# Optimization experiments

Hardware: AMD Instinct MI355X
Metric: run time of the kernel (lower is better)

The kernel has to match this reference:

```python
"""Hybrid post-norm (DeepNorm) decoder layer with two parallel, gate-merged token mixers.

Input  x: (BATCH, SEQ, D_MODEL) float32, the residual stream.
Output  : (BATCH, SEQ, D_MODEL).

Each layer computes:
  proj = x @ W_in, one combined projection whose columns are partitioned into
         HGRN2 [q | f | i | g], attention [q | k | v], branch gates [gate_A | gate_B]
  y_A  = HGRN2 gated linear recurrence with state expansion (chunkwise, causal) @ W_A
  y_B  = sliding-window (128) GQA with rotary and learned per-head sinks (banded blocks) @ W_B
  x    = LN(alpha * x + (sigmoid(gate_A) * y_A + sigmoid(gate_B) * y_B) @ W_out)
  x    = LN(alpha * x + relu(x @ W1)^2 @ W2)
"""
import jax, jax.numpy as jnp
from jax import lax

D_MODEL = 2048
BATCH = 1
SEQ = 8192
DEPTH = 1

HG_HEADS = 8
HG_HEAD_DIM = 128
HG_WIDTH = HG_HEADS * HG_HEAD_DIM
HG_CHUNK = 64
ATT_HEADS = 16
ATT_KV_HEADS = 4
ATT_HEAD_DIM = 64
ATT_GROUP = ATT_HEADS // ATT_KV_HEADS
ATT_WIDTH = ATT_HEADS * ATT_HEAD_DIM
KV_WIDTH = ATT_KV_HEADS * ATT_HEAD_DIM
WINDOW = 128
ATT_BLOCK = 128
ROPE_THETA = 10000.0
D_FF = 4 * D_MODEL
ALPHA = (2 * DEPTH) ** 0.25
BETA = (8 * DEPTH) ** -0.25
LN_EPS = 1e-5
RMS_EPS = 1e-6

SPLIT_SIZES = (HG_WIDTH, HG_WIDTH, HG_WIDTH, HG_WIDTH,
               ATT_WIDTH, KV_WIDTH, KV_WIDTH,
               D_MODEL, D_MODEL)
D_IN = sum(SPLIT_SIZES)


def _split_points():
    pts, acc = [], 0
    for s in SPLIT_SIZES[:-1]:
        acc += s
        pts.append(acc)
    return pts


def layer_norm(x, gain, bias):
    xf = x.astype(jnp.float32)
    mu = jnp.mean(xf, axis=-1, keepdims=True)
    var = jnp.mean(jnp.square(xf - mu), axis=-1, keepdims=True)
    y = (xf - mu) * lax.rsqrt(var + LN_EPS) * gain.astype(jnp.float32) + bias.astype(jnp.float32)
    return y.astype(x.dtype)


def hgrn2_mixer(q, f_logit, i, g, lb, norm_gain):
    """q, f_logit, i, g: (B, S, HG_WIDTH); lb: (HG_WIDTH,) lower bound; returns (B, S, HG_WIDTH)."""
    B, S, _ = q.shape
    f32 = jnp.float32
    lb = lb.astype(f32)
    f = lb + (1.0 - lb) * jax.nn.sigmoid(f_logit.astype(f32))
    log_f = jnp.log(f)
    k = 1.0 - f
    qf = jax.nn.silu(q.astype(f32))
    nc = S // HG_CHUNK

    def to_chunks(t):
        return t.reshape(B, nc, HG_CHUNK, HG_HEADS, HG_HEAD_DIM).transpose(1, 0, 3, 2, 4)

    qc, kc, vc, lc = to_chunks(qf), to_chunks(k), to_chunks(i.astype(f32)), to_chunks(log_f)
    causal = jnp.tril(jnp.ones((HG_CHUNK, HG_CHUNK), dtype=bool))[:, :, None]

    def step(state, inp):
        q_, k_, v_, l_ = inp
        b = jnp.cumsum(l_, axis=2)
        o_inter = jnp.einsum('bhtk,bhkv->bhtv', q_ * jnp.exp(b), state)
        diff = b[:, :, :, None, :] - b[:, :, None, :, :]
        decay = jnp.exp(jnp.where(causal, diff, -jnp.inf))
        scores = jnp.einsum('bhtk,bhtsk,bhsk->bhts', q_, decay, k_)
        o = o_inter + jnp.einsum('bhts,bhsv->bhtv', scores, v_)
        b_last = b[:, :, -1:, :]
        k_dec = k_ * jnp.exp(b_last - b)
        state = jnp.exp(b_last[:, :, 0, :])[..., None] * state + jnp.einsum('bhsk,bhsv->bhkv', k_dec, v_)
        return state, o

    state0 = jnp.zeros((B, HG_HEADS, HG_HEAD_DIM, HG_HEAD_DIM), f32)
    _, oc = lax.scan(step, state0, (qc, kc, vc, lc))
    o = oc.transpose(1, 0, 3, 2, 4).reshape(B, S, HG_HEADS, HG_HEAD_DIM)
    o = o * lax.rsqrt(jnp.mean(jnp.square(o), axis=-1, keepdims=True) + RMS_EPS)
    o = o.reshape(B, S, HG_WIDTH) * norm_gain.astype(f32)
    o = o * jax.nn.silu(g.astype(f32))
    return o.astype(q.dtype)


def rope(t, pos):
    """t: (B,S,H,D); rotary over the full head dim (half-split pairing)."""
    half = t.shape[-1] // 2
    inv = ROPE_THETA ** (-jnp.arange(half, dtype=jnp.float32) / half)
    ang = pos.astype(jnp.float32)[:, None] * inv[None, :]
    cos = jnp.cos(ang)[None, :, None, :]
    sin = jnp.sin(ang)[None, :, None, :]
    tf = t.astype(jnp.float32)
    t1, t2 = tf[..., :half], tf[..., half:]
    return jnp.concatenate([t1 * cos - t2 * sin, t2 * cos + t1 * sin], axis=-1).astype(t.dtype)


def swa_sink_attention(q, k, v, sinks):
    """q: (B,S,Hq,D); k, v: (B,S,Hkv,D); sinks: (Hq,). Causal window of WINDOW keys."""
    B, S = q.shape[:2]
    f32 = jnp.float32
    nb = S // ATT_BLOCK
    qb = q.reshape(B, nb, ATT_BLOCK, ATT_KV_HEADS, ATT_GROUP, ATT_HEAD_DIM).astype(f32)

    def with_prev(t):
        tb = t.reshape(B, nb, ATT_BLOCK, ATT_KV_HEADS, ATT_HEAD_DIM).astype(f32)
        prev = jnp.pad(tb, ((0, 0), (1, 0), (0, 0), (0, 0), (0, 0)))[:, :-1]
        return jnp.concatenate([prev, tb], axis=2)

    kb, vb = with_prev(k), with_prev(v)
    scale = ATT_HEAD_DIM ** -0.5
    scores = jnp.einsum('bnqkgd,bnskd->bnkgqs', qb, kb) * scale
    qi = jnp.arange(ATT_BLOCK)[:, None] + ATT_BLOCK
    si = jnp.arange(2 * ATT_BLOCK)[None, :]
    rel = qi - si
    band = (rel >= 0) & (rel < WINDOW)
    key_pos = jnp.arange(nb)[:, None] * ATT_BLOCK - ATT_BLOCK + si
    valid = band[None] & (key_pos >= 0)[:, None, :]
    scores = jnp.where(valid[None, :, None, None], scores, -jnp.inf)
    sink = sinks.astype(f32).reshape(ATT_KV_HEADS, ATT_GROUP)[None, None, :, :, None, None]
    m = jnp.maximum(jnp.max(scores, axis=-1, keepdims=True), sink)
    p = jnp.exp(scores - m)
    probs = p / (jnp.sum(p, axis=-1, keepdims=True) + jnp.exp(sink - m))
    out = jnp.einsum('bnkgqs,bnskd->bnqkgd', probs, vb)
    return out.reshape(B, S, ATT_WIDTH).astype(q.dtype)


def setup_inputs(seed: int = 0) -> dict:
    key = jax.random.key(seed)
    ks = jax.random.split(key, 16)
    f32 = jnp.float32
    x = jax.random.normal(ks[0], (BATCH, SEQ, D_MODEL), f32)
    w_in = jax.random.normal(ks[1], (DEPTH, D_MODEL, D_IN), f32) * D_MODEL ** -0.5
    hg_lb_logits = jax.random.normal(ks[2], (DEPTH + 1, HG_WIDTH), f32) * 0.5
    hg_norm_gain = 1.0 + 0.02 * jax.random.normal(ks[3], (DEPTH, HG_WIDTH), f32)
    attn_sinks = jax.random.normal(ks[4], (DEPTH, ATT_HEADS), f32)
    w_branch_a = jax.random.normal(ks[5], (DEPTH, HG_WIDTH, D_MODEL), f32) * (HG_WIDTH ** -0.5) * BETA
    w_branch_b = jax.random.normal(ks[6], (DEPTH, ATT_WIDTH, D_MODEL), f32) * (ATT_WIDTH ** -0.5) * BETA
    w_out = jax.random.normal(ks[7], (DEPTH, D_MODEL, D_MODEL), f32) * (D_MODEL ** -0.5) * BETA
    ln1_gain = 1.0 + 0.02 * jax.random.normal(ks[8], (DEPTH, D_MODEL), f32)
    ln1_bias = 0.02 * jax.random.normal(ks[9], (DEPTH, D_MODEL), f32)
    w_ff1 = jax.random.normal(ks[10], (DEPTH, D_MODEL, D_FF), f32) * (D_MODEL ** -0.5) * BETA
    w_ff2 = jax.random.normal(ks[11], (DEPTH, D_FF, D_MODEL), f32) * (D_FF ** -0.5) * BETA
    ln2_gain = 1.0 + 0.02 * jax.random.normal(ks[12], (DEPTH, D_MODEL), f32)
    ln2_bias = 0.02 * jax.random.normal(ks[13], (DEPTH, D_MODEL), f32)
    return {"x": x, "w_in": w_in, "hg_lb_logits": hg_lb_logits, "hg_norm_gain": hg_norm_gain,
            "attn_sinks": attn_sinks, "w_branch_a": w_branch_a, "w_branch_b": w_branch_b,
            "w_out": w_out, "ln1_gain": ln1_gain, "ln1_bias": ln1_bias, "w_ff1": w_ff1,
            "w_ff2": w_ff2, "ln2_gain": ln2_gain, "ln2_bias": ln2_bias}


def reference(x, w_in, hg_lb_logits, hg_norm_gain, attn_sinks, w_branch_a, w_branch_b,
              w_out, ln1_gain, ln1_bias, w_ff1, w_ff2, ln2_gain, ln2_bias):
    B, S, _ = x.shape
    pos = jnp.arange(S)
    lb_all = jnp.cumsum(jax.nn.softmax(hg_lb_logits.astype(jnp.float32), axis=0), axis=0)
    splits = _split_points()
    for l in range(DEPTH):
        proj = x @ w_in[l]
        hq, hf, hi, hg, aq, ak, av, ga, gb = jnp.split(proj, splits, axis=-1)
        y_a = hgrn2_mixer(hq, hf, hi, hg, lb_all[l], hg_norm_gain[l]) @ w_branch_a[l]
        q = rope(aq.reshape(B, S, ATT_HEADS, ATT_HEAD_DIM), pos)
        k = rope(ak.reshape(B, S, ATT_KV_HEADS, ATT_HEAD_DIM), pos)
        v = av.reshape(B, S, ATT_KV_HEADS, ATT_HEAD_DIM)
        y_b = swa_sink_attention(q, k, v, attn_sinks[l]) @ w_branch_b[l]
        mixed = jax.nn.sigmoid(ga) * y_a + jax.nn.sigmoid(gb) * y_b
        x = layer_norm(ALPHA * x + mixed @ w_out[l], ln1_gain[l], ln1_bias[l])
        h = jnp.square(jax.nn.relu(x @ w_ff1[l])) @ w_ff2[l]
        x = layer_norm(ALPHA * x + h, ln2_gain[l], ln2_bias[l])
    return x
```

## Files before the change

### kernel.hip

```cpp
#include <hip/hip_runtime.h>
#include <hip/hip_cooperative_groups.h>
#include <cstdio>
#include <cstdint>
namespace cg = cooperative_groups;

constexpr int SEQ = 8192, DM = 2048, DIN = 9728, DFF = 8192;
constexpr float ALPHA = 1.189207115002721f;
constexpr float LOG2E = 1.4426950408889634f;
constexpr size_t MiB = 1ull << 20;
constexpr size_t WS_CTL = 0, WS_ROPE = 1 * MiB, WS_DTOT = 3 * MiB;
constexpr size_t WS_WIN = 4 * MiB, WS_XB = 42 * MiB;
constexpr size_t WS_WAB = 4 * MiB, WS_WOUT = 12 * MiB;
constexpr size_t WS_L = 20 * MiB, WS_SINIT = 36 * MiB;
constexpr size_t WS_W1 = 20 * MiB, WS_W2 = 52 * MiB;
constexpr size_t WS_SGA = 84 * MiB, WS_X1B = 84 * MiB;
constexpr size_t WS_SGB = 116 * MiB, WS_OAB = 148 * MiB, WS_LF = 180 * MiB, WS_AQ = 212 * MiB;
constexpr size_t WS_H1 = 116 * MiB;
constexpr size_t WS_QH = 244 * MiB, WS_HV = 260 * MiB, WS_MIX = 244 * MiB, WS_GS = 276 * MiB, WS_AK = 292 * MiB, WS_AV = 296 * MiB;
constexpr size_t WS_END = 300 * MiB;
namespace pg8 {
#define PG8_LAS __attribute__((address_space(3)))
typedef unsigned short bf16_t;
typedef short bf16x8 __attribute__((ext_vector_type(8)));
typedef float f32x4 __attribute__((ext_vector_type(4)));
// ... 117 lines not shown
                        const f32x4 o1 = (t1 * cs - t2 * sn) * rs, o2 = (t2 * cs + t1 * sn) * rs;
                        const int hc = cb + bj * HALF + (wc >> 1) * 64 + i0;
                        u32x2 w1, w2; w1.x = cvt_pk_bf16(o1[0], o1[1]); w1.y = cvt_pk_bf16(o1[2], o1[3]); w2.x = cvt_pk_bf16(o2[0], o2[1]); w2.y = cvt_pk_bf16(o2[2], o2[3]);
                        *(u32x2*)(dst + (size_t)row * ld + hc) = w1; *(u32x2*)(dst + (size_t)row * ld + hc + 32) = w2; } }
        } else {
            const float* src = (mode == 2) ? x : out;
#pragma unroll
            for (int ai = 0; ai < 2; ++ai)
#pragma unroll
                for (int m = 0; m < 4; ++m) { const int row = row0 + ai * HALF + m * 16;
#pragma unroll
                    for (int bj = 0; bj < 2; ++bj) { const size_t off = (size_t)row * DM + pn * 256 + ct0 + bj * HALF;
                        const f32x4 s0 = *(const f32x4*)(src + off), s1 = *(const f32x4*)(src + off + 4);
                        *(f32x4*)(out + off) = s0 * ALPHA + acc[ai][bj][m][0]; *(f32x4*)(out + off + 4) = s1 * ALPHA + acc[ai][bj][m][1]; } }
        }
    }
};
template <class Epi, class Sched, bool ALIGN_EPI = false, bool SP2 = false>
__device__ __forceinline__ void gemm_phase(PG8_LAS unsigned char* lds, const Gemm g, const Sched& S, const Epi& E) {
    const int tid = threadIdx.x, wid = __builtin_amdgcn_readfirstlane(tid >> 6), lane = tid & 63, wr = wid >> 2, wc = wid & 3, fr = lane & 15, fq = lane >> 4;
    const int K = g.K, nt = K / BK;
    unsigned voffA[2], voffB[2];
#pragma unroll
    for (int i = 0; i < 2; ++i) { int R, C; stage_rc(tid * 16 + i * 8192, R, C); const int Rb = Epi::PERM ? ((R & ~31) + perm32(R & 31)) : R;
        voffA[i] = (unsigned)(R * K + C) * 2u; voffB[i] = (unsigned)(Rb * K + C) * 2u; }
    const size_t kstep = (size_t)(BK * 2);
    const size_t hstep = (size_t)HALF * K * 2;
    const size_t tstep = 2 * hstep;
    const unsigned ldsw = (unsigned)wid * 1024u;
    const int aoff = lds_byte(wr * 64 + fr, fq * 8), boff = lds_byte(wc * 32 + fr, fq * 8);
#define PG8_SA(b, h) (((b) * 2 + (h)) * HTB)
#define PG8_SB(b, h) ((4 + (b) * 2 + (h)) * HTB)
#define PG8_STAGE(bufoff, gbase, voff) do { _Pragma("unroll") for (int _i = 0; _i < 2; ++_i) \
        __builtin_amdgcn_global_load_lds((const unsigned*)((const char*)(gbase) + (voff)[_i]), (PG8_LAS unsigned*)(lds + (bufoff) + ldsw + _i * 8192), 16, 0, 0); } while (0)
#define PG8_LDA(dst, b, h) do { _Pragma("unroll") for (int m = 0; m < 4; ++m) _Pragma("unroll") for (int k = 0; k < 2; ++k) dst[m][k] = *(const PG8_LAS bf16x8*)(lds + PG8_SA(b, h) + aoff + m * 2048 + k * 1024); } while (0)
#define PG8_LDB(dst, b, h) do { _Pragma("unroll") for (int n = 0; n < 2; ++n) _Pragma("unroll") for (int k = 0; k < 2; ++k) dst[n][k] = *(const PG8_LAS bf16x8*)(lds + PG8_SB(b, h) + boff + n * 2048 + k * 1024); } while (0)
#define PG8_MMA(ai, bj, At, Bt) do { __builtin_amdgcn_s_setprio(1); _Pragma("unroll") for (int m = 0; m < 4; ++m) _Pragma("unroll") for (int n = 0; n < 2; ++n) _Pragma("unroll") for (int k = 0; k < 2; ++k) \
        acc[ai][bj][m][n] = __builtin_amdgcn_mfma_f32_16x16x32_bf16(Bt[n][k], At[m][k], acc[ai][bj][m][n], 0, 0, 0); __builtin_amdgcn_s_setprio(0); } while (0)
#define PG8_WAIT_V(n) asm volatile("s_waitcnt vmcnt(" #n ")" ::: "memory")
#define PG8_WAIT_L(n) asm volatile("s_waitcnt lgkmcnt(" #n ")" ::: "memory")
#define PG8_BAR __builtin_amdgcn_s_barrier()
#define PG8_SCHED __builtin_amdgcn_sched_barrier(0)
    Unit cur, nxt; int ui = 0;
    if (!S.next(0, cur)) return;
    f32x4 acc[2][2][4][2];
#pragma unroll
    for (int a = 0; a < 2; ++a)
#pragma unroll
        for (int b = 0; b < 2; ++b)
#pragma unroll
            for (int m = 0; m < 4; ++m)
#pragma unroll
                for (int n = 0; n < 2; ++n) acc[a][b][m][n] = (f32x4){0.f, 0.f, 0.f, 0.f};
    bf16x8 At[4][2], B0[2][2], B1[2][2];
    const char* cA = (const char*)g.A + (size_t)cur.pm * tstep; const char* cB = (const char*)g.Bt + (size_t)cur.pn * tstep;
    S.a_ready(cur);
    if constexpr (SP2) {
        PG8_STAGE(PG8_SB(0, 0), cB, voffB); PG8_STAGE(PG8_SB(0, 1), cB + hstep, voffB); PG8_STAGE(PG8_SA(0, 0), cA, voffA); PG8_STAGE(PG8_SA(0, 1), cA + hstep, voffA);
        if (wr == 1) PG8_BAR;
        PG8_WAIT_V(2); PG8_BAR;
        PG8_STAGE(PG8_SB(1, 0), cB + kstep, voffB); PG8_STAGE(PG8_SA(1, 0), cA + kstep, voffA); PG8_STAGE(PG8_SB(1, 1), cB + hstep + kstep, voffB);
        PG8_WAIT_V(6); PG8_BAR;
    } else {
        PG8_STAGE(PG8_SB(0, 0), cB, voffB); PG8_STAGE(PG8_SA(0, 0), cA, voffA); PG8_STAGE(PG8_SB(0, 1), cB + hstep, voffB); PG8_STAGE(PG8_SA(0, 1), cA + hstep, voffA);
        if (wr == 1) PG8_BAR;
        PG8_WAIT_V(4); PG8_BAR;
        PG8_STAGE(PG8_SB(1, 0), cB + kstep, voffB); PG8_STAGE(PG8_SA(1, 0), cA + kstep, voffA); PG8_STAGE(PG8_SB(1, 1), cB + hstep + kstep, voffB);
        PG8_WAIT_V(6); PG8_BAR;
    }
    for (;;) {
        const bool has_next = S.next(ui + 1, nxt);
        const char* nA = has_next ? (const char*)g.A + (size_t)nxt.pm * tstep : cA; const char* nB = has_next ? (const char*)g.Bt + (size_t)nxt.pn * tstep : cB;
        for (int t = 0; t < nt; t += 2) {
            if (E.mode == 1 && t == (nt >> 1)) E.mid(acc, cur, wr, wc, fr, fq);
            const bool last = (t == nt - 2);
            const char* a1 = cA + (size_t)(t + 1) * kstep;
            const char* a2 = last ? nA : cA + (size_t)(t + 2) * kstep; const char* b2 = last ? nB : cB + (size_t)(t + 2) * kstep;
            const char* a3 = a2 + kstep; const char* b3 = b2 + kstep;
            if (last && has_next) S.a_ready(nxt);
            if constexpr (SP2) {
            PG8_LDB(B0, 0, 0); PG8_LDB(B1, 0, 1); PG8_SCHED; PG8_LDA(At, 0, 0); PG8_STAGE(PG8_SA(1, 1), a1 + hstep, voffA);
            PG8_WAIT_V(8); PG8_WAIT_L(0); PG8_BAR; PG8_MMA(0, 0, At, B0); PG8_MMA(0, 1, At, B1); PG8_BAR; PG8_SCHED;
            PG8_LDA(At, 0, 1); PG8_STAGE(PG8_SB(0, 0), b2, voffB); PG8_STAGE(PG8_SB(0, 1), b2 + hstep, voffB); PG8_STAGE(PG8_SA(0, 0), a2, voffA);
            PG8_WAIT_V(8); PG8_WAIT_L(0); PG8_BAR; PG8_MMA(1, 0, At, B0); PG8_MMA(1, 1, At, B1); PG8_BAR; PG8_SCHED;
            PG8_LDB(B0, 1, 0); PG8_LDB(B1, 1, 1); PG8_SCHED; PG8_LDA(At, 1, 0); PG8_STAGE(PG8_SA(0, 1), a2 + hstep, voffA);
            PG8_WAIT_V(8); PG8_WAIT_L(0); PG8_BAR; PG8_MMA(0, 0, At, B0); PG8_MMA(0, 1, At, B1); PG8_BAR; PG8_SCHED;
            PG8_LDA(At, 1, 1); PG8_STAGE(PG8_SB(1, 0), b3, voffB); PG8_STAGE(PG8_SB(1, 1), b3 + hstep, voffB); PG8_STAGE(PG8_SA(1, 0), a3, voffA);
            PG8_WAIT_V(8); PG8_WAIT_L(0); PG8_BAR; PG8_MMA(1, 0, At, B0); PG8_MMA(1, 1, At, B1); PG8_BAR; PG8_SCHED;
            } else {
            PG8_LDB(B0, 0, 0); PG8_SCHED; PG8_LDA(At, 0, 0); PG8_STAGE(PG8_SA(1, 1), a1 + hstep, voffA);
            PG8_WAIT_L(8); PG8_BAR; PG8_WAIT_L(0); PG8_MMA(0, 0, At, B0); PG8_BAR; PG8_SCHED;
            PG8_LDB(B1, 0, 1); PG8_STAGE(PG8_SB(0, 0), b2, voffB);
            PG8_BAR; PG8_WAIT_L(0); PG8_MMA(0, 1, At, B1); PG8_BAR;
            PG8_LDA(At, 0, 1); PG8_STAGE(PG8_SA(0, 0), a2, voffA);
            PG8_BAR; PG8_WAIT_L(0); PG8_MMA(1, 0, At, B0); PG8_BAR; PG8_SCHED;
            PG8_STAGE(PG8_SB(0, 1), b2 + hstep, voffB);
            PG8_WAIT_V(6); PG8_BAR; PG8_MMA(1, 1, At, B1); PG8_BAR;
            PG8_LDB(B0, 1, 0); PG8_SCHED; PG8_LDA(At, 1, 0); PG8_STAGE(PG8_SA(0, 1), a2 + hstep, voffA);
            PG8_WAIT_L(8); PG8_BAR; PG8_WAIT_L(0); PG8_MMA(0, 0, At, B0); PG8_BAR; PG8_SCHED;
            PG8_LDB(B1, 1, 1); PG8_STAGE(PG8_SB(1, 0), b3, voffB);
            PG8_BAR; PG8_WAIT_L(0); PG8_MMA(0, 1, At, B1); PG8_BAR;
            PG8_LDA(At, 1, 1); PG8_STAGE(PG8_SA(1, 0), a3, voffA);
            PG8_BAR; PG8_WAIT_L(0); PG8_MMA(1, 0, At, B0); PG8_BAR; PG8_SCHED;
            PG8_STAGE(PG8_SB(1, 1), b3 + hstep, voffB);
            PG8_WAIT_V(6); PG8_BAR; PG8_MMA(1, 1, At, B1); PG8_BAR;
            }
        }
        if constexpr (ALIGN_EPI) { if (wr == 0) PG8_BAR; }
        if constexpr (!Epi::AFTER_DRAIN) { E(acc, cur, wr, wc, fr, fq); S.done(cur); }
        if (!has_next) break;
#pragma unroll
        for (int a = 0; a < 2; ++a)
#pragma unroll
            for (int b = 0; b < 2; ++b)
#pragma unroll
                for (int m = 0; m < 4; ++m)
#pragma unroll
                    for (int n = 0; n < 2; ++n) acc[a][b][m][n] = (f32x4){0.f, 0.f, 0.f, 0.f};
        cur = nxt; cA = nA; cB = nB; ++ui;
        if constexpr (ALIGN_EPI) { if (wr == 1) PG8_BAR; }
    }
    PG8_WAIT_V(0);
    if constexpr (!ALIGN_EPI) { if (wr == 0) PG8_BAR; }
    PG8_BAR;
    if constexpr (Epi::AFTER_DRAIN) { E.fused(acc, cur, wr, wc, fr, fq, lds, wid, lane); S.done(cur); }
#undef PG8_SA
#undef PG8_SB
#undef PG8_STAGE
#undef PG8_LDA
#undef PG8_LDB
#undef PG8_MMA
#undef PG8_WAIT_V
#undef PG8_WAIT_L
#undef PG8_BAR
#undef PG8_SCHED
}
}

#define LAS __attribute__((address_space(3)))
typedef unsigned short bf16;
typedef unsigned v4u __attribute__((ext_vector_type(4)));
typedef unsigned v2u __attribute__((ext_vector_type(2)));
typedef float f32x4 __attribute__((ext_vector_type(4)));
typedef float f32x16 __attribute__((ext_vector_type(16)));
typedef short s16x4 __attribute__((ext_vector_type(4)));
typedef short s16x8 __attribute__((ext_vector_type(8)));
constexpr int NWAVES = 8, NTHR = 512;
constexpr int RING_BYTES = 131072, LDS_BYTES = 147456;
#define LDS_WAIT() asm volatile("s_waitcnt lgkmcnt(0)" ::: "memory")
__device__ __forceinline__ unsigned f2bf(float f) { unsigned u = __builtin_bit_cast(unsigned, f); return (u + 0x7fffu + ((u >> 16) & 1u)) >> 16; }
__device__ __forceinline__ unsigned pk2(float lo, float hi) { return f2bf(lo) | (f2bf(hi) << 16); }
__device__ __forceinline__ float bf2f(unsigned short h) { return __uint_as_float((unsigned)h << 16); }

struct Frame { LAS unsigned char* lds; int tid, lane, wave, G, vcu; unsigned char* ws; };

__device__ __forceinline__ int rope_rowmap(int n) {
    if (n < 4096 || n >= 5376) return n;
    const int d = n & 63, nn = d >> 5, w = (d >> 4) & 1, fq = (d >> 2) & 3, j = d & 3;
    return (n & ~63) + 32 * w + 8 * fq + 4 * nn + j;
}
__device__ __forceinline__ void transpose_item(const float* W, int N, bf16* WT, int ldd, int koff, bool rmap, LAS float* scr, int item, int lane) {
    const int nblk = N / 32, kb = item / nblk, nb = item % nblk, k0 = 64 * kb, n0 = 32 * nb;
#pragma unroll 8
    for (int i = 0; i < 32; ++i) { const int kk = 2 * i + (lane >> 5); scr[kk * 33 + (lane & 31)] = W[(size_t)(k0 + kk) * N + n0 + (lane & 31)]; }
    LDS_WAIT(); asm volatile("" ::: "memory");
    const int c = lane & 7;
#pragma unroll
    for (int j = 0; j < 4; ++j) { const int n = (lane >> 3) + 8 * j; const LAS float* s = scr + (8 * c) * 33 + n;
        v4u o; o.x = pk2(s[0 * 33], s[1 * 33]); o.y = pk2(s[2 * 33], s[3 * 33]); o.z = pk2(s[4 * 33], s[5 * 33]); o.w = pk2(s[6 * 33], s[7 * 33]);
        const int drow = rmap ? rope_rowmap(n0 + n) : (n0 + n);
        *(v4u*)(WT + (size_t)drow * ldd + koff + k0 + 8 * c) = o; }
    LDS_WAIT(); asm volatile("" ::: "memory");
}
__device__ __forceinline__ void transpose_weight(Frame& F, const float* W, int K, int N, bf16* WT, int ldd, int koff, bool rmap) {
    LAS float* scr = (LAS float*)(F.lds + F.wave * 16384);
    const int gw = F.vcu * NWAVES + F.wave, NGW = F.G * NWAVES, nitems = (K / 64) * (N / 32);
    for (int it = gw; it < nitems; it += NGW) transpose_item(W, N, WT, ldd, koff, rmap, scr, it, F.lane);
}
__device__ __forceinline__ float wave_sum(float v) {
#pragma unroll
    for (int o = 1; o < 64; o <<= 1) v += __shfl_xor(v, o);
    return v;
}
__device__ __forceinline__ void ln_phase(Frame& F, float* io, const float* gain, const float* bias, bf16* xb) {
    const int gw = F.vcu * NWAVES + F.wave, NGW = F.G * NWAVES;
    for (int r = gw; r < SEQ; r += NGW) {
        f32x4* p = (f32x4*)(io + (size_t)r * DM) + F.lane;
        f32x4 v[8]; float s = 0.f;
#pragma unroll
        for (int j = 0; j < 8; ++j) { v[j] = p[64 * j]; s += (v[j].x + v[j].y) + (v[j].z + v[j].w); }
        const float mean = wave_sum(s) * (1.f / DM); float s2 = 0.f;
#pragma unroll
        for (int j = 0; j < 8; ++j) { v[j] = v[j] - mean; s2 += (v[j].x * v[j].x + v[j].y * v[j].y) + (v[j].z * v[j].z + v[j].w * v[j].w); }
        const float rstd = 1.f / sqrtf(wave_sum(s2) * (1.f / DM) + 1e-5f);
#pragma unroll
        for (int j = 0; j < 8; ++j) { const f32x4 g = ((const f32x4*)gain)[64 * j + F.lane], b = ((const f32x4*)bias)[64 * j + F.lane];
            const f32x4 o = v[j] * rstd * g + b; p[64 * j] = o;
            if (xb) { v2u w; w.x = pk2(o.x, o.y); w.y = pk2(o.z, o.w); ((v2u*)(xb + (size_t)r * DM))[64 * j + F.lane] = w; } }
    }
}

constexpr int HL_QT = 0, HL_KT = 17408, HL_KH = 34816, HL_DV = 51200, HL_VT = 53248, HL_OS = 70656, HL_RED = 104448;
template <bool OUT> __device__ __forceinline__ void hgrn_unit(Frame& F, int u, const float* gain) {
    const int j = u >> 3, h = u & 7, tid = F.tid, lane = F.lane, w = F.wave, I = tid >> 7, k = tid & 127, dvl = lane & 15, q4 = lane >> 4;
    const float* lf = (const float*)(F.ws + WS_LF); const bf16* qh = (const bf16*)(F.ws + WS_QH); const bf16* hv = (const bf16*)(F.ws + WS_HV); const bf16* gs = (const bf16*)(F.ws + WS_GS);
    bf16* oab = (bf16*)(F.ws + WS_OAB);
    LAS bf16* Qt = (LAS bf16*)(F.lds + HL_QT); LAS bf16* Kt = (LAS bf16*)(F.lds + HL_KT); LAS bf16* KH = (LAS bf16*)(F.lds + HL_KH);
    LAS float* DV = (LAS float*)(F.lds + HL_DV); LAS bf16* VT = (LAS bf16*)(F.lds + HL_VT); LAS float* OS = (LAS float*)(F.lds + HL_OS); LAS float* RED = (LAS float*)(F.lds + HL_RED);
    f32x4 S[8];
    if (OUT) { const f32x4* sp = (const f32x4*)(F.ws + WS_SINIT) + (size_t)u * 4096 + w * 512 + lane;
#pragma unroll
        for (int j8 = 0; j8 < 8; ++j8) S[j8] = sp[j8 * 64]; }
    else {
#pragma unroll
        for (int j8 = 0; j8 < 8; ++j8) S[j8] = (f32x4){0.f, 0.f, 0.f, 0.f}; }
    float btot = 0.f;
    for (int ms = 0; ms < 4; ++ms) {
        const int t0 = 256 * j + 64 * ms;
        {
            const float* lfp = lf + (size_t)(t0 + 16 * I) * 1024 + h * 128 + k;
            float lv[16], b[16], kk[16];
#pragma unroll
            for (int i = 0; i < 16; ++i) lv[i] = lfp[(size_t)i * 1024];
            float qv[16];
            if (OUT) { const bf16* qp = qh + (size_t)(t0 + 16 * I) * 1024 + h * 128 + k;
#pragma unroll
                for (int i = 0; i < 16; ++i) qv[i] = bf2f(qp[(size_t)i * 1024]); }
            float run = 0.f;
#pragma unroll
            for (int i = 0; i < 16; ++i) { kk[i] = 1.0f - __expf(lv[i]); run += lv[i]; b[i] = run; }
            btot += run;
            unsigned pw[8];
#pragma unroll
            for (int i = 0; i < 8; ++i) pw[i] = pk2(kk[2 * i] * __expf(run - b[2 * i]), kk[2 * i + 1] * __expf(run - b[2 * i + 1]));
            LAS v4u* khp = (LAS v4u*)(KH + (I * 128 + k) * 16);
            khp[0] = (v4u){pw[0], pw[1], pw[2], pw[3]}; khp[1] = (v4u){pw[4], pw[5], pw[6], pw[7]};
            DV[I * 128 + k] = __expf(run);
            if (OUT) {
#pragma unroll
                for (int i = 0; i < 16; ++i) { Qt[(16 * I + i) * 136 + k] = (bf16)f2bf(qv[i] * __expf(b[i])); Kt[(16 * I + i) * 136 + k] = (bf16)f2bf(kk[i] * __expf(fminf(-b[i], 80.f))); } }
#pragma unroll
            for (int c = 0; c < 2; ++c) { const int ch = tid + 512 * c, tok = ch >> 4, dv0 = (ch & 15) * 8;
                const v4u vv = *(const v4u*)(hv + (size_t)(t0 + tok) * 1024 + h * 128 + dv0);
                VT[(dv0 + 0) * 68 + tok] = (bf16)(vv.x & 0xffffu); VT[(dv0 + 1) * 68 + tok] = (bf16)(vv.x >> 16);
                VT[(dv0 + 2) * 68 + tok] = (bf16)(vv.y & 0xffffu); VT[(dv0 + 3) * 68 + tok] = (bf16)(vv.y >> 16);
                VT[(dv0 + 4) * 68 + tok] = (bf16)(vv.z & 0xffffu); VT[(dv0 + 5) * 68 + tok] = (bf16)(vv.z >> 16);
                VT[(dv0 + 6) * 68 + tok] = (bf16)(vv.w & 0xffffu); VT[(dv0 + 7) * 68 + tok] = (bf16)(vv.w >> 16); }
        }
        __syncthreads();
#pragma unroll 1
        for (int I2 = 0; I2 < 4; ++I2) {
            const s16x4 vfrag = *(const LAS s16x4*)(VT + (16 * w + dvl) * 68 + 16 * I2 + 4 * q4);
            if (OUT) {
                f32x4 o = (f32x4){0.f, 0.f, 0.f, 0.f};
#pragma unroll
                for (int j8 = 0; j8 < 8; ++j8) { const s16x4 qf = *(const LAS s16x4*)(Qt + (16 * I2 + dvl) * 136 + 16 * j8 + 4 * q4);
                    v2u sw; sw.x = pk2(S[j8][0], S[j8][1]); sw.y = pk2(S[j8][2], S[j8][3]);
                    o = __builtin_amdgcn_mfma_f32_16x16x16bf16_1k(qf, __builtin_bit_cast(s16x4, sw), o, 0, 0, 0); }
                f32x4 sc = (f32x4){0.f, 0.f, 0.f, 0.f};
#pragma unroll
                for (int jj = 0; jj < 4; ++jj) { const s16x8 kf = *(const LAS s16x8*)(Kt + (16 * I2 + dvl) * 136 + 32 * jj + 8 * q4), qf8 = *(const LAS s16x8*)(Qt + (16 * I2 + dvl) * 136 + 32 * jj + 8 * q4);
                    sc = __builtin_amdgcn_mfma_f32_16x16x32_bf16(kf, qf8, sc, 0, 0, 0); }
#pragma unroll
                for (int r = 0; r < 4; ++r) if (4 * q4 + r > dvl) sc[r] = 0.f;
                v2u pwv; pwv.x = pk2(sc[0], sc[1]); pwv.y = pk2(sc[2], sc[3]);
                o = __builtin_amdgcn_mfma_f32_16x16x16bf16_1k(__builtin_bit_cast(s16x4, pwv), vfrag, o, 0, 0, 0);
#pragma unroll
                for (int r = 0; r < 4; ++r) OS[(16 * I2 + 4 * q4 + r) * 132 + 16 * w + dvl] = o[r];
            }
#pragma unroll
            for (int j8 = 0; j8 < 8; ++j8) { const f32x4 dsc = *(const LAS f32x4*)(DV + I2 * 128 + 16 * j8 + 4 * q4);
                const s16x4 af = *(const LAS s16x4*)(KH + (I2 * 128 + 16 * j8 + dvl) * 16 + 4 * q4);
                S[j8] = __builtin_amdgcn_mfma_f32_16x16x16bf16_1k(af, vfrag, S[j8] * dsc, 0, 0, 0); }
        }
        __syncthreads();
        if (OUT) {
            const int t = tid >> 3, seg = tid & 7; float ov[16]; float ss = 0.f;
#pragma unroll
            for (int e = 0; e < 16; e += 4) { const f32x4 x4 = *(const LAS f32x4*)(OS + t * 132 + 16 * seg + e); ov[e] = x4.x; ov[e + 1] = x4.y; ov[e + 2] = x4.z; ov[e + 3] = x4.w; ss += (x4.x * x4.x + x4.y * x4.y) + (x4.z * x4.z + x4.w * x4.w); }
            ss += __shfl_xor(ss, 1); ss += __shfl_xor(ss, 2); ss += __shfl_xor(ss, 4);
            const float rsn = 1.0f / sqrtf(ss * (1.0f / 128.0f) + 1e-6f);
            const int cg0 = h * 128 + 16 * seg;
            const v4u g0 = *(const v4u*)(gs + (size_t)(t0 + t) * 1024 + cg0), g1 = *(const v4u*)(gs + (size_t)(t0 + t) * 1024 + cg0 + 8);
            const unsigned gw[8] = {g0.x, g0.y, g0.z, g0.w, g1.x, g1.y, g1.z, g1.w};
            unsigned ow[8];
#pragma unroll
            for (int e = 0; e < 8; ++e) { const float a = ov[2 * e] * rsn * gain[cg0 + 2 * e] * __uint_as_float(gw[e] << 16), bb = ov[2 * e + 1] * rsn * gain[cg0 + 2 * e + 1] * __uint_as_float(gw[e] & 0xffff0000u); ow[e] = pk2(a, bb); }
            v4u* op = (v4u*)(oab + (size_t)(t0 + t) * 2048 + cg0);
            op[0] = (v4u){ow[0], ow[1], ow[2], ow[3]}; op[1] = (v4u){ow[4], ow[5], ow[6], ow[7]};
        }
    }
    if (!OUT) {
        f32x4* lp = (f32x4*)(F.ws + WS_L) + (size_t)u * 4096 + w * 512 + lane;
#pragma unroll
        for (int j8 = 0; j8 < 8; ++j8) lp[j8 * 64] = S[j8];
        RED[I * 128 + k] = btot;
        __syncthreads();
        if (tid < 128) ((float*)(F.ws + WS_DTOT))[u * 128 + tid] = __expf((RED[tid] + RED[128 + tid]) + (RED[256 + tid] + RED[384 + tid]));
        __syncthreads();
    }
}
__device__ __forceinline__ void hgrn_scan(Frame& F) {
    const int idx = F.vcu * NTHR + F.tid; if (idx >= 8 * 4096) return;
    const int h = idx >> 12, e = idx & 4095, ln = e & 63, j8 = (e >> 6) & 7, dk0 = 16 * j8 + 4 * (ln >> 4);
    const f32x4* L = (const f32x4*)(F.ws + WS_L); f32x4* SI = (f32x4*)(F.ws + WS_SINIT); const float* DT = (const float*)(F.ws + WS_DTOT);
    f32x4 S = (f32x4){0.f, 0.f, 0.f, 0.f};
#pragma unroll 1
    for (int jb = 0; jb < 32; jb += 8) {
        f32x4 l[8], d[8];
#pragma unroll
        for (int i = 0; i < 8; ++i) { const int u = (jb + i) * 8 + h; l[i] = L[(size_t)u * 4096 + e]; d[i] = *(const f32x4*)(DT + u * 128 + dk0); }
#pragma unroll
        for (int i = 0; i < 8; ++i) { const int u = (jb + i) * 8 + h; SI[(size_t)u * 4096 + e] = S; S = S * d[i] + l[i]; }
    }
}

constexpr int AL_K = 0, AL_VT = 36864, AL_L = 36864 + 33792;
__device__ __forceinline__ int crow(int r, int hi) { return (r & 3) + 8 * (r >> 2) + 4 * hi; }
__device__ __forceinline__ void attn_unit(Frame& F, int u, const float* sinks) {
    const int n = u >> 2, kvh = u & 3, tid = F.tid, lane = F.lane, w = F.wave, r32 = lane & 31, hi = lane >> 5;
    const bf16* aq = (const bf16*)(F.ws + WS_AQ); const bf16* ak = (const bf16*)(F.ws + WS_AK); const bf16* av = (const bf16*)(F.ws + WS_AV); bf16* oab = (bf16*)(F.ws + WS_OAB);
    LAS bf16* Ks = (LAS bf16*)(F.lds + AL_K); LAS bf16* VT = (LAS bf16*)(F.lds + AL_VT); LAS float* LW = (LAS float*)(F.lds + AL_L) + w * 32;
    __syncthreads();
#pragma unroll
    for (int c = 0; c < 4; ++c) { const int ch = tid + 512 * c, s = ch >> 3, d0 = (ch & 7) * 8; const int tok = 128 * (n - 1) + s;
        v4u kv = (v4u){0u, 0u, 0u, 0u}, vv = (v4u){0u, 0u, 0u, 0u};
        if (tok >= 0) { kv = *(const v4u*)(ak + (size_t)tok * 256 + kvh * 64 + d0); vv = *(const v4u*)(av + (size_t)tok * 256 + kvh * 64 + d0); }
        *(LAS v4u*)(Ks + s * 72 + d0) = kv;
        VT[(d0 + 0) * 264 + s] = (bf16)(vv.x & 0xffffu); VT[(d0 + 1) * 264 + s] = (bf16)(vv.x >> 16);
        VT[(d0 + 2) * 264 + s] = (bf16)(vv.y & 0xffffu); VT[(d0 + 3) * 264 + s] = (bf16)(vv.y >> 16);
        VT[(d0 + 4) * 264 + s] = (bf16)(vv.z & 0xffffu); VT[(d0 + 5) * 264 + s] = (bf16)(vv.z >> 16);
        VT[(d0 + 6) * 264 + s] = (bf16)(vv.w & 0xffffu); VT[(d0 + 7) * 264 + s] = (bf16)(vv.w >> 16); }
    __syncthreads();
    const int g = w >> 1, hq = kvh * 4 + g; const float sink2 = sinks[hq] * LOG2E;
#pragma unroll 1
    for (int sb = 0; sb < 2; ++sb) {
        const int q0 = (w & 1) * 64 + 32 * sb, a = q0 >> 5;
        s16x8 qr[4];
#pragma unroll
        for (int d0 = 0; d0 < 4; ++d0) qr[d0] = *(const s16x8*)(aq + (size_t)(128 * n + q0 + r32) * 1024 + hq * 64 + 16 * d0 + 8 * hi);
        f32x16 sc[5];
#pragma unroll
        for (int kt = 0; kt < 5; ++kt) { sc[kt] = (f32x16){};
#pragma unroll
            for (int d0 = 0; d0 < 4; ++d0) { const s16x8 kf = *(const LAS s16x8*)(Ks + (32 * (a + kt) + r32) * 72 + 16 * d0 + 8 * hi);
                sc[kt] = __builtin_amdgcn_mfma_f32_32x32x16_bf16(kf, qr[d0], sc[kt], 0, 0, 0); } }
        const int qi = q0 + r32; float mx = sink2;
#pragma unroll
        for (int kt = 0; kt < 5; ++kt)
#pragma unroll
            for (int r = 0; r < 16; ++r) { const int s = 32 * (a + kt) + crow(r, hi); const bool ok = (s > qi) && (s <= qi + 128) && (n > 0 || s >= 128);
                sc[kt][r] = ok ? sc[kt][r] : -INFINITY; mx = fmaxf(mx, sc[kt][r]); }
        mx = fmaxf(mx, __shfl_xor(mx, 32));
        float l = 0.f;
#pragma unroll
        for (int kt = 0; kt < 5; ++kt)
#pragma unroll
            for (int r = 0; r < 16; ++r) { const float p = __builtin_amdgcn_exp2f(sc[kt][r] - mx); sc[kt][r] = p; l += p; }
        l += __shfl_xor(l, 32); l += __builtin_amdgcn_exp2f(sink2 - mx);
        if (hi == 0) LW[r32] = 1.0f / l;
        f32x16 o[2]; o[0] = (f32x16){}; o[1] = (f32x16){};
#pragma unroll
        for (int kt = 0; kt < 5; ++kt)
#pragma unroll
            for (int sl = 0; sl < 2; ++sl) {
                v4u pw; pw.x = pk2(sc[kt][8 * sl + 0], sc[kt][8 * sl + 1]); pw.y = pk2(sc[kt][8 * sl + 2], sc[kt][8 * sl + 3]); pw.z = pk2(sc[kt][8 * sl + 4], sc[kt][8 * sl + 5]); pw.w = pk2(sc[kt][8 * sl + 6], sc[kt][8 * sl + 7]);
                const s16x8 pf = __builtin_bit_cast(s16x8, pw); const int kb = 32 * (a + kt) + 16 * sl + 4 * hi;
#pragma unroll
                for (int dt = 0; dt < 2; ++dt) { const v2u v0 = *(const LAS v2u*)(VT + (32 * dt + r32) * 264 + kb), v1 = *(const LAS v2u*)(VT + (32 * dt + r32) * 264 + kb + 8);
                    const v4u vw = (v4u){v0.x, v0.y, v1.x, v1.y};
                    o[dt] = __builtin_amdgcn_mfma_f32_32x32x16_bf16(pf, __builtin_bit_cast(s16x8, vw), o[dt], 0, 0, 0); } }
        LDS_WAIT(); asm volatile("" ::: "memory");
        bf16* op = oab + (size_t)(128 * n + q0) * 2048 + 1024 + hq * 64 + r32;
#pragma unroll
        for (int r = 0; r < 16; ++r) { const int qq = crow(r, hi); const float li = LW[qq];
            op[(size_t)qq * 2048] = (bf16)f2bf(o[0][r] * li); op[(size_t)qq * 2048 + 32] = (bf16)f2bf(o[1][r] * li); }
        LDS_WAIT(); asm volatile("" ::: "memory");
    }
}

struct Args { const float* in[14]; float* out; unsigned char* ws; };
__global__ void __launch_bounds__(NTHR, 2) fwd_kernel(Args args) {
    extern __shared__ __attribute__((aligned(16))) unsigned char lds[];
    cg::grid_group grid = cg::this_grid();
    Frame F; F.lds = (LAS unsigned char*)lds; F.tid = threadIdx.x; F.lane = F.tid & 63; F.wave = __builtin_amdgcn_readfirstlane(F.tid >> 6);
    F.G = gridDim.x; { const int bx = blockIdx.x; F.vcu = (F.G % 8 == 0) ? (bx % 8) * (F.G / 8) + bx / 8 : bx; }
    F.ws = args.ws;
    const float* x = args.in[0]; const float* w_in = args.in[1]; const float* lbl = args.in[2]; const float* hgain = args.in[3]; const float* sinks = args.in[4];
    const float* w_a = args.in[5]; const float* w_b = args.in[6]; const float* w_out = args.in[7]; const float* ln1g = args.in[8]; const float* ln1b = args.in[9];
    const float* w_ff1 = args.in[10]; const float* w_ff2 = args.in[11]; const float* ln2g = args.in[12]; const float* ln2b = args.in[13];
    unsigned char* ws = args.ws; float* out = args.out;
    const int gtid = F.vcu * NTHR + F.tid, GT = F.G * NTHR;

    transpose_weight(F, w_in, DM, DIN, (bf16*)(ws + WS_WIN), DM, 0, true);
    for (size_t i = gtid; i < (size_t)SEQ * DM / 4; i += GT) { const f32x4 v = ((const f32x4*)x)[i]; v2u o; o.x = pk2(v.x, v.y); o.y = pk2(v.z, v.w); ((v2u*)(ws + WS_XB))[i] = o; }
    for (int i = gtid; i < SEQ * 32; i += GT) { const int pos = i >> 5, fi = i & 31; const float inv = exp2f(-(float)fi * (13.287712379549449f / 32.0f));
        const float ang = (float)pos * inv; double rv = (double)ang * 0.15915494309189535; rv -= floor(rv); const float rf = (float)rv;
        float* rp = (float*)(ws + WS_ROPE) + (size_t)pos * 64 + fi; rp[0] = __builtin_amdgcn_cosf(rf); rp[32] = __builtin_amdgcn_sinf(rf); }
    grid.sync();
    { pg8::Gemm g{(const pg8::bf16_t*)(ws + WS_XB), (const pg8::bf16_t*)(ws + WS_WIN), SEQ, DIN, DM}; pg8::StaticOrder S; S.init(SEQ, DIN, F.G, (int)blockIdx.x);
#ifndef SKIP_G0
      pg8::Epi E{0, ws, x, lbl, out}; pg8::gemm_phase<pg8::Epi, pg8::StaticOrder, true, true>(F.lds, g, S, E); }
#else
 }
#endif
    grid.sync();
#ifndef SKIP_HA
    for (int u = blockIdx.x; u < 256; u += F.G) hgrn_unit<false>(F, u, hgain);
#endif
#ifndef SKIP_AT
    for (int u = blockIdx.x; u < 256; u += F.G) attn_unit(F, u, sinks);
#endif
    grid.sync();
#ifndef SKIP_SC
    hgrn_scan(F);
#endif
    transpose_weight(F, w_a, 1024, DM, (bf16*)(ws + WS_WAB), 2048, 0, false);
    transpose_weight(F, w_b, 1024, DM, (bf16*)(ws + WS_WAB), 2048, 1024, false);
    transpose_weight(F, w_out, DM, DM, (bf16*)(ws + WS_WOUT), 2048, 0, false);
    grid.sync();
#ifndef SKIP_HC
    for (int u = blockIdx.x; u < 256; u += F.G) hgrn_unit<true>(F, u, hgain);
#endif
    grid.sync();
    { pg8::Gemm g{(const pg8::bf16_t*)(ws + WS_OAB), (const pg8::bf16_t*)(ws + WS_WAB), SEQ, DM, 2048}; pg8::StaticOrder S; S.init(SEQ, DM, F.G, (int)blockIdx.x);
#ifndef SKIP_G1
      pg8::Epi E{1, ws, x, lbl, out}; pg8::gemm_phase<pg8::Epi, pg8::StaticOrder, true, true>(F.lds, g, S, E); }
#else
 }
#endif
    grid.sync();
    { pg8::Gemm g{(const pg8::bf16_t*)(ws + WS_MIX), (const pg8::bf16_t*)(ws + WS_WOUT), SEQ, DM, DM}; pg8::StaticOrder S; S.init(SEQ, DM, F.G, (int)blockIdx.x);
#ifndef SKIP_G2
      pg8::Epi E{2, ws, x, lbl, out}; pg8::gemm_phase<pg8::Epi, pg8::StaticOrder, true, true>(F.lds, g, S, E); }
#else
 }
#endif
    grid.sync();
    ln_phase(F, out, ln1g, ln1b, (bf16*)(ws + WS_X1B));
    transpose_weight(F, w_ff1, DM, DFF, (bf16*)(ws + WS_W1), DM, 0, false);
    transpose_weight(F, w_ff2, DFF, DM, (bf16*)(ws + WS_W2), DFF, 0, false);
    grid.sync();
    { pg8::Gemm g{(const pg8::bf16_t*)(ws + WS_X1B), (const pg8::bf16_t*)(ws + WS_W1), SEQ, DFF, DM}; pg8::StaticOrder S; S.init(SEQ, DFF, F.G, (int)blockIdx.x);
#ifndef SKIP_G3
      pg8::Epi E{3, ws, x, lbl, out}; pg8::gemm_phase<pg8::Epi, pg8::StaticOrder, true, true>(F.lds, g, S, E); }
#else
 }
#endif
    grid.sync();
    { pg8::Gemm g{(const pg8::bf16_t*)(ws + WS_H1), (const pg8::bf16_t*)(ws + WS_W2), SEQ, DM, DFF}; pg8::StaticOrder S; S.init(SEQ, DM, F.G, (int)blockIdx.x);
#ifndef SKIP_G4
      pg8::Epi E{4, ws, x, lbl, out}; pg8::gemm_phase<pg8::Epi, pg8::StaticOrder, true, true>(F.lds, g, S, E); }
#else
 }
#endif
    grid.sync();
    ln_phase(F, out, ln2g, ln2b, nullptr);
}

extern "C" void kernel_launch(void* const* d_in, const int* in_sizes, int n_in, void* d_out, int out_size, void* d_ws, size_t ws_size, hipStream_t stream) {
    static int grid = 0;
    if (grid == 0) {
        if (n_in != 14 || in_sizes[0] != SEQ * DM || out_size != SEQ * DM || ws_size < WS_END) { fprintf(stderr, "kernel_launch: unexpected shapes (n_in %d, ws %zu)\n", n_in, ws_size); grid = -1; return; }
        int dev = 0, cus = 0, per_cu = 0;
        hipGetDevice(&dev); hipDeviceGetAttribute(&cus, hipDeviceAttributeMultiprocessorCount, dev);
        if (hipFuncSetAttribute((const void*)fwd_kernel, hipFuncAttributeMaxDynamicSharedMemorySize, LDS_BYTES) != hipSuccess) { fprintf(stderr, "kernel_launch: hipFuncSetAttribute failed\n"); grid = -1; return; }
        if (hipOccupancyMaxActiveBlocksPerMultiprocessor(&per_cu, (const void*)fwd_kernel, NTHR, LDS_BYTES) != hipSuccess || per_cu < 1) { fprintf(stderr, "kernel_launch: occupancy query says %d\n", per_cu); per_cu = 1; }
        (void)hipGetLastError();
        grid = cus * (per_cu > 1 ? 1 : per_cu);
    }
    if (grid < 0) return;
    Args a{};
    for (int i = 0; i < 14; ++i) a.in[i] = (const float*)d_in[i];
    a.out = (float*)d_out; a.ws = (unsigned char*)d_ws;
    void* kargs[] = {&a};
    hipError_t e = hipLaunchCooperativeKernel((const void*)fwd_kernel, dim3(grid), dim3(NTHR), kargs, LDS_BYTES, stream);
    if (e != hipSuccess) fprintf(stderr, "kernel_launch: cooperative launch failed: %s (grid %d)\n", hipGetErrorString(e), grid);
}
```

Before: 1.368 ms.

## Replace cooperative grid syncs with hierarchical per-XCD atomic barrier

Replaces the nine grid.sync calls after the first with a custom two-level barrier. Blocks first arrive on a per-XCD counter, then one representative per XCD arrives on a top-level counter, with generation words used for release. The aim is to cut the cross-die atomic traffic and latency that a flat grid-wide barrier incurs on a multi-XCD part. In exchange it adds hand-written memory fences, spin loops with a timeout escape, and LDS-cached participant counts, which carry correctness and deadlock risk.

```diff
diff --git a/kernel.hip b/kernel.hip
--- a/kernel.hip
+++ b/kernel.hip
@@ -293,6 +293,74 @@
 __device__ __forceinline__ unsigned pk2(float lo, float hi) { return f2bf(lo) | (f2bf(hi) << 16); }
 __device__ __forceinline__ float bf2f(unsigned short h) { return __uint_as_float((unsigned)h << 16); }
 
+#define XB_TMO      128
+#define XB_XCNT(j)  (256  + 64 * (j))
+#define XB_XSUB(j)  (1280 + 64 * (j))
+#define XB_XGEN(j)  (2304 + 64 * (j))
+#define XB_TOP      3328
+#define XB_TOPGEN   3392
+#define XCD_BAR_WORDS 3456
+#define XB_SPIN_CAP (1u << 18)
+
+__device__ __forceinline__ unsigned xb_ld(unsigned* p)              { return __hip_atomic_load(p, __ATOMIC_RELAXED, __HIP_MEMORY_SCOPE_AGENT); }
+__device__ __forceinline__ unsigned xb_add(unsigned* p, unsigned v) { return __hip_atomic_fetch_add(p, v, __ATOMIC_RELAXED, __HIP_MEMORY_SCOPE_AGENT); }
+__device__ __forceinline__ unsigned xb_xcc_id() { return (unsigned)__builtin_amdgcn_s_getreg((3 << 11) | 20) & 0xFu; }
+#define XB_SPIN(cond, bar) do { unsigned _sp = 0; while (cond) { __builtin_amdgcn_s_sleep(1); \
+    if ((++_sp & 255u) == 0u) { if (xb_ld(&(bar)[XB_TMO])) break; if (_sp > XB_SPIN_CAP) { atomicAdd(&(bar)[XB_TMO], 1u); break; } } } } while (0)
+
+struct XcdBarrier {
+    unsigned* bar; unsigned x;
+    volatile LAS unsigned* st;
+};
+
+__device__ __forceinline__ XcdBarrier xcd_barrier_post(unsigned* bar, volatile LAS unsigned* st) {
+    XcdBarrier b; b.bar = bar; b.x = xb_xcc_id(); b.st = st;
+    if (threadIdx.x == 0) (void)xb_add(&bar[XB_XCNT(b.x)], 1u);
+    return b;
+}
+__device__ __forceinline__ void xcd_barrier_complete(unsigned* bar, unsigned x, unsigned& nloc, unsigned& nx) {
+    const unsigned G = gridDim.x * gridDim.y * gridDim.z;
+    unsigned sum, cnt, mine, sp = 0u;
+    for (;;) {
+        sum = 0u; cnt = 0u; mine = 0u;
+#pragma unroll
+        for (unsigned j = 0; j < 16; ++j) { const unsigned c = xb_ld(&bar[XB_XCNT(j)]); sum += c; cnt += (c > 0u) ? 1u : 0u; mine = (j == x) ? c : mine; }
+        if (sum == G) break;
+        __builtin_amdgcn_s_sleep(1);
+        if ((++sp & 255u) == 0u) { if (xb_ld(&bar[XB_TMO])) break; if (sp > XB_SPIN_CAP) { atomicAdd(&bar[XB_TMO], 1u); break; } }
+    }
+    nloc = mine > 0u ? mine : 1u; nx = cnt > 0u ? cnt : 1u;
+}
+
+__device__ __forceinline__ void xcd_barrier(const XcdBarrier& b) {
+    asm volatile("s_waitcnt vmcnt(0)" ::: "memory");
+    __syncthreads();
+    if (threadIdx.x == 0) {
+        unsigned* bar = b.bar;
+        __builtin_amdgcn_s_waitcnt(0);
+        unsigned nloc = b.st[0], nx = b.st[1];
+        if (nloc == 0u) { xcd_barrier_complete(bar, b.x, nloc, nx); b.st[0] = nloc; b.st[1] = nx; }
+        const unsigned old = xb_add(&bar[XB_XSUB(b.x)], 1u);
+        const unsigned gen = old / nloc;
+        if (old + 1u == (gen + 1u) * nloc) {
+            __builtin_amdgcn_fence(__ATOMIC_RELEASE, "agent");
+            asm volatile("s_waitcnt vmcnt(0)" ::: "memory");
+            const unsigned og = xb_add(&bar[XB_TOP], 1u);
+            const unsigned tg = og / nx;
+            if (og + 1u == (tg + 1u) * nx) xb_add(&bar[XB_TOPGEN], 1u);
+            else XB_SPIN(xb_ld(&bar[XB_TOPGEN]) == tg, bar);
+            __builtin_amdgcn_fence(__ATOMIC_ACQUIRE, "agent");
+            xb_add(&bar[XB_XGEN(b.x)], 1u);
+            asm volatile("s_waitcnt vmcnt(0)" ::: "memory");
+        } else {
+            XB_SPIN(xb_ld(&bar[XB_XGEN(b.x)]) == gen, bar);
+            __builtin_amdgcn_fence(__ATOMIC_ACQUIRE, "agent");
+            asm volatile("s_waitcnt vmcnt(0)" ::: "memory");
+        }
+    }
+    __syncthreads();
+}
+
 struct Frame { LAS unsigned char* lds; int tid, lane, wave, G, vcu; unsigned char* ws; };
 
 __device__ __forceinline__ int rope_rowmap(int n) {
@@ -527,6 +595,11 @@
     Frame F; F.lds = (LAS unsigned char*)lds; F.tid = threadIdx.x; F.lane = F.tid & 63; F.wave = __builtin_amdgcn_readfirstlane(F.tid >> 6);
     F.G = gridDim.x; { const int bx = blockIdx.x; F.vcu = (F.G % 8 == 0) ? (bx % 8) * (F.G / 8) + bx / 8 : bx; }
     F.ws = args.ws;
+    volatile LAS unsigned* MISC = (volatile LAS unsigned*)(F.lds + RING_BYTES + 320);
+    if (F.tid < 64) ((LAS unsigned*)(F.lds + RING_BYTES))[F.tid + 64] = 0u, ((LAS unsigned*)(F.lds + RING_BYTES))[F.tid] = 0u;
+    unsigned* barw = (unsigned*)(args.ws + WS_CTL) + 4096;
+    if (blockIdx.x == 0) for (int q = F.tid; q < XCD_BAR_WORDS; q += NTHR) __hip_atomic_store(barw + q, 0u, __ATOMIC_RELAXED, __HIP_MEMORY_SCOPE_AGENT);
+    __syncthreads();
     const float* x = args.in[0]; const float* w_in = args.in[1]; const float* lbl = args.in[2]; const float* hgain = args.in[3]; const float* sinks = args.in[4];
     const float* w_a = args.in[5]; const float* w_b = args.in[6]; const float* w_out = args.in[7]; const float* ln1g = args.in[8]; const float* ln1b = args.in[9];
     const float* w_ff1 = args.in[10]; const float* w_ff2 = args.in[11]; const float* ln2g = args.in[12]; const float* ln2b = args.in[13];
@@ -539,63 +612,64 @@
         const float ang = (float)pos * inv; double rv = (double)ang * 0.15915494309189535; rv -= floor(rv); const float rf = (float)rv;
         float* rp = (float*)(ws + WS_ROPE) + (size_t)pos * 64 + fi; rp[0] = __builtin_amdgcn_cosf(rf); rp[32] = __builtin_amdgcn_sinf(rf); }
     grid.sync();
+    XcdBarrier bar = xcd_barrier_post(barw, MISC + 8);
     { pg8::Gemm g{(const pg8::bf16_t*)(ws + WS_XB), (const pg8::bf16_t*)(ws + WS_WIN), SEQ, DIN, DM}; pg8::StaticOrder S; S.init(SEQ, DIN, F.G, (int)blockIdx.x);
 #ifndef SKIP_G0
       pg8::Epi E{0, ws, x, lbl, out}; pg8::gemm_phase<pg8::Epi, pg8::StaticOrder, true, true>(F.lds, g, S, E); }
 #else
  }
 #endif
-    grid.sync();
+    xcd_barrier(bar);
 #ifndef SKIP_HA
     for (int u = blockIdx.x; u < 256; u += F.G) hgrn_unit<false>(F, u, hgain);
 #endif
 #ifndef SKIP_AT
     for (int u = blockIdx.x; u < 256; u += F.G) attn_unit(F, u, sinks);
 #endif
-    grid.sync();
+    xcd_barrier(bar);
 #ifndef SKIP_SC
     hgrn_scan(F);
 #endif
     transpose_weight(F, w_a, 1024, DM, (bf16*)(ws + WS_WAB), 2048, 0, false);
     transpose_weight(F, w_b, 1024, DM, (bf16*)(ws + WS_WAB), 2048, 1024, false);
     transpose_weight(F, w_out, DM, DM, (bf16*)(ws + WS_WOUT), 2048, 0, false);
-    grid.sync();
+    xcd_barrier(bar);
 #ifndef SKIP_HC
     for (int u = blockIdx.x; u < 256; u += F.G) hgrn_unit<true>(F, u, hgain);
 #endif
-    grid.sync();
+    xcd_barrier(bar);
     { pg8::Gemm g{(const pg8::bf16_t*)(ws + WS_OAB), (const pg8::bf16_t*)(ws + WS_WAB), SEQ, DM, 2048}; pg8::StaticOrder S; S.init(SEQ, DM, F.G, (int)blockIdx.x);
 #ifndef SKIP_G1
       pg8::Epi E{1, ws, x, lbl, out}; pg8::gemm_phase<pg8::Epi, pg8::StaticOrder, true, true>(F.lds, g, S, E); }
 #else
  }
 #endif
-    grid.sync();
+    xcd_barrier(bar);
     { pg8::Gemm g{(const pg8::bf16_t*)(ws + WS_MIX), (const pg8::bf16_t*)(ws + WS_WOUT), SEQ, DM, DM}; pg8::StaticOrder S; S.init(SEQ, DM, F.G, (int)blockIdx.x);
 #ifndef SKIP_G2
       pg8::Epi E{2, ws, x, lbl, out}; pg8::gemm_phase<pg8::Epi, pg8::StaticOrder, true, true>(F.lds, g, S, E); }
 #else
  }
 #endif
-    grid.sync();
+    xcd_barrier(bar);
     ln_phase(F, out, ln1g, ln1b, (bf16*)(ws + WS_X1B));
     transpose_weight(F, w_ff1, DM, DFF, (bf16*)(ws + WS_W1), DM, 0, false);
     transpose_weight(F, w_ff2, DFF, DM, (bf16*)(ws + WS_W2), DFF, 0, false);
-    grid.sync();
+    xcd_barrier(bar);
     { pg8::Gemm g{(const pg8::bf16_t*)(ws + WS_X1B), (const pg8::bf16_t*)(ws + WS_W1), SEQ, DFF, DM}; pg8::StaticOrder S; S.init(SEQ, DFF, F.G, (int)blockIdx.x);
 #ifndef SKIP_G3
       pg8::Epi E{3, ws, x, lbl, out}; pg8::gemm_phase<pg8::Epi, pg8::StaticOrder, true, true>(F.lds, g, S, E); }
 #else
  }
 #endif
-    grid.sync();
+    xcd_barrier(bar);
     { pg8::Gemm g{(const pg8::bf16_t*)(ws + WS_H1), (const pg8::bf16_t*)(ws + WS_W2), SEQ, DM, DFF}; pg8::StaticOrder S; S.init(SEQ, DM, F.G, (int)blockIdx.x);
 #ifndef SKIP_G4
       pg8::Epi E{4, ws, x, lbl, out}; pg8::gemm_phase<pg8::Epi, pg8::StaticOrder, true, true>(F.lds, g, S, E); }
 #else
  }
 #endif
-    grid.sync();
+    xcd_barrier(bar);
     ln_phase(F, out, ln2g, ln2b, nullptr);
 }
 
```

Result: faster. 1.154 ms (-15.7%).
